# Kernel tuning notes

Hardware: AMD Instinct MI355X
Metric: run time of the kernel (lower is better)

The kernel has to match this reference:

```python
import math
import jax
import jax.numpy as jnp
from jax import lax


D_MODEL = 1024
BATCH = 2
SEQ = 16384
DEPTH = 4

GRID_W = 64
CTX_LEN = 256
N_MIXERS = 3
D_FF = 4 * D_MODEL
NORM_EPS = 1e-6

DN_K_HEADS = 8
DN_V_HEADS = 16
DN_HEAD_K = 128
DN_HEAD_V = 128
DN_GROUP = DN_V_HEADS // DN_K_HEADS
DN_K_DIM = DN_K_HEADS * DN_HEAD_K
DN_V_DIM = DN_V_HEADS * DN_HEAD_V
DN_QKV_DIM = 2 * DN_K_DIM + DN_V_DIM
DN_IN_DIM = DN_QKV_DIM + DN_V_DIM + 4 * DN_V_HEADS
SHORT_CONV = 5
DN_CHUNK = 64

GLA_HEADS = 4
GLA_K_DIM = D_MODEL // 2
GLA_V_DIM = D_MODEL
GLA_HEAD_K = GLA_K_DIM // GLA_HEADS
GLA_HEAD_V = GLA_V_DIM // GLA_HEADS
GLA_GATE_RANK = 16
GLA_GATE_NORMALIZER = 16.0
GLA_IN_DIM = 2 * GLA_K_DIM + 2 * GLA_V_DIM + 2 * GLA_GATE_RANK
GLA_CHUNK = 64

ATTN_Q_HEADS = 8
ATTN_KV_HEADS = 2
ATTN_HEAD_DIM = 128
ATTN_GROUP = ATTN_Q_HEADS // ATTN_KV_HEADS
ATTN_Q_DIM = ATTN_Q_HEADS * ATTN_HEAD_DIM
ATTN_KV_DIM = ATTN_KV_HEADS * ATTN_HEAD_DIM
ATTN_IN_DIM = ATTN_Q_DIM + 2 * ATTN_KV_DIM
Q_BLOCK = 128
ROPE_THETA = 10000.0


F32 = jnp.float32


def rms_norm(x, g):
    xf = x.astype(F32)
    y = xf * lax.rsqrt(jnp.mean(xf * xf, axis=-1, keepdims=True) + NORM_EPS)
    return (y * g.astype(F32)).astype(x.dtype)


def l2_normalize(x):
    xf = x.astype(F32)
    return xf * lax.rsqrt(jnp.sum(xf * xf, axis=-1, keepdims=True) + NORM_EPS)


def modulate(h, shift, scale):
    return h * (1.0 + scale) + shift


def squared_relu_ffn(h, w1, w2):
    return jnp.square(jax.nn.relu(h @ w1)) @ w2


def short_conv(u, w):
    n = u.shape[1]
    pad = SHORT_CONV // 2
    up = jnp.pad(u, ((0, 0), (pad, pad), (0, 0)))
    out = up[:, 0:n] * w[:, 0]
    for tap in range(1, SHORT_CONV):
        out = out + up[:, tap:tap + n] * w[:, tap]
    return out


def to_chunks(t, chunk):
    b, h, n = t.shape[:3]
    t = t.reshape((b, h, n // chunk, chunk) + t.shape[3:])
    return jnp.moveaxis(t, 2, 0)


def from_chunks(t):
    t = jnp.moveaxis(t, 0, 2)
    b, h, nc, chunk = t.shape[:4]
    return t.reshape((b, h, nc * chunk) + t.shape[4:])


def time_flip(t):
    return jnp.flip(t, axis=2)


def identity(t):
    return t


def axial_rope_tables(n_rows):
    row = jnp.repeat(jnp.arange(n_rows), GRID_W).astype(F32)
    col = jnp.tile(jnp.arange(GRID_W), n_rows).astype(F32)
    axis_dim = ATTN_HEAD_DIM // 2
    inv_freq = jnp.power(ROPE_THETA, -jnp.arange(0, axis_dim, 2, dtype=F32) / axis_dim)
    ang_row = row[:, None] * inv_freq
    ang_col = col[:, None] * inv_freq
    return jnp.cos(ang_row), jnp.sin(ang_row), jnp.cos(ang_col), jnp.sin(ang_col)


def rotate_pairs(x, cos, sin):
    x1, x2 = jnp.split(x, 2, axis=-1)
    cs, sn = cos[:, None, :], sin[:, None, :]
    return jnp.concatenate([x1 * cs - x2 * sn, x1 * sn + x2 * cs], axis=-1)


def apply_axial_rope(x, tables):
    cos_r, sin_r, cos_c, sin_c = tables
    xf = x.astype(F32)
    half = ATTN_HEAD_DIM // 2
    y = jnp.concatenate([rotate_pairs(xf[..., :half], cos_r, sin_r),
                         rotate_pairs(xf[..., half:], cos_c, sin_c)], axis=-1)
    return y.astype(x.dtype)


def gated_delta_rule(q, k, v, g, beta, state):
    c = DN_CHUNK
    tri = jnp.tril(jnp.ones((c, c), dtype=bool))
    strict = jnp.tril(jnp.ones((c, c), dtype=bool), -1)
    eye = jnp.eye(c, dtype=F32)

    def step(s, xs):
        qc, kc, vc, gc, bc = xs
        qc = jnp.repeat(qc, DN_GROUP, axis=1)
        kc = jnp.repeat(kc, DN_GROUP, axis=1)
        gcum = jnp.cumsum(gc, axis=-1)
        decay = jnp.exp(jnp.where(tri, gcum[..., :, None] - gcum[..., None, :], -jnp.inf))
        kk = jnp.einsum('bhid,bhjd->bhij', kc, kc)
        m = jnp.where(strict, bc[..., :, None] * kk * decay, 0.0)
        rhs = jnp.concatenate([vc * bc[..., None], kc * (bc * jnp.exp(gcum))[..., None]], axis=-1)
        sol = lax.linalg.triangular_solve(eye + m, rhs, left_side=True, lower=True, unit_diagonal=True)
        u, w = sol[..., :DN_HEAD_V], sol[..., DN_HEAD_V:]
        v_new = u - jnp.einsum('bhid,bhdv->bhiv', w, s)
        a_qk = jnp.einsum('bhid,bhjd->bhij', qc, kc) * decay
        o = (jnp.einsum('bhid,bhdv->bhiv', qc * jnp.exp(gcum)[..., None], s)
             + jnp.einsum('bhij,bhjv->bhiv', a_qk, v_new))
        tail = jnp.exp(gcum[..., -1:] - gcum)
        s = (s * jnp.exp(gcum[..., -1])[..., None, None]
             + jnp.einsum('bhjd,bhjv->bhdv', kc * tail[..., None], v_new))
        return s, o

    xs = (to_chunks(q, c), to_chunks(k, c), to_chunks(v, c), to_chunks(g, c), to_chunks(beta, c))
    state, o = lax.scan(step, state, xs)
    return from_chunks(o), state


def gla_rule(q, k, v, gk, state):
    c = GLA_CHUNK
    tri = jnp.tril(jnp.ones((c, c), dtype=bool))[:, :, None]

    def step(s, xs):
        qc, kc, vc, gc = xs
        bcum = jnp.cumsum(gc, axis=-2)
        rel = jnp.exp(jnp.where(tri, bcum[..., :, None, :] - bcum[..., None, :, :], -jnp.inf))
        a_qk = jnp.einsum('bhid,bhjd,bhijd->bhij', qc, kc, rel)
        o = (jnp.einsum('bhij,bhjv->bhiv', a_qk, vc)
             + jnp.einsum('bhid,bhdv->bhiv', qc * jnp.exp(bcum), s))
        last = bcum[..., -1:, :]
        s = (s * jnp.exp(last[..., 0, :])[..., None]
             + jnp.einsum('bhjd,bhjv->bhdv', kc * jnp.exp(last - bcum), vc))
        return s, o

    xs = (to_chunks(q, c), to_chunks(k, c), to_chunks(v, c), to_chunks(gk, c))
    state, o = lax.scan(step, state, xs)
    return from_chunks(o), state


def deltanet_mixer(hx, hc, w_in, conv_w, a_log, dt_bias, norm_g, w_out, with_ctx_out):
    def project(h):
        bsz, n, _ = h.shape
        p = h @ w_in
        qkv = jax.nn.silu(short_conv(p[..., :DN_QKV_DIM], conv_w))
        z = p[..., DN_QKV_DIM:DN_QKV_DIM + DN_V_DIM]
        ab = p[..., DN_QKV_DIM + DN_V_DIM:].astype(F32)
        q = l2_normalize(qkv[..., :DN_K_DIM].reshape(bsz, n, DN_K_HEADS, DN_HEAD_K)) * DN_HEAD_K ** -0.5
        k = l2_normalize(qkv[..., DN_K_DIM:2 * DN_K_DIM].reshape(bsz, n, DN_K_HEADS, DN_HEAD_K))
        v = qkv[..., 2 * DN_K_DIM:].reshape(bsz, n, DN_V_HEADS, DN_HEAD_V).astype(F32)
        a = ab[..., :2 * DN_V_HEADS].reshape(bsz, n, 2, DN_V_HEADS)
        b = ab[..., 2 * DN_V_HEADS:].reshape(bsz, n, 2, DN_V_HEADS)
        g = -jnp.exp(a_log.astype(F32)) * jax.nn.softplus(a + dt_bias.astype(F32))
        beta = jax.nn.sigmoid(b)
        return (jnp.swapaxes(q, 1, 2), jnp.swapaxes(k, 1, 2), jnp.swapaxes(v, 1, 2),
                jnp.moveaxis(g, 1, -1), jnp.moveaxis(beta, 1, -1), z)

    qx, kx, vx, gx, bx, zx = project(hx)
    qc, kc, vc, gc, bc, zc = project(hc)
    bsz = hx.shape[0]
    out_x, out_c = [], []
    for d in range(2):
        flip = time_flip if d == 1 else identity
        state0 = jnp.zeros((bsz, DN_V_HEADS, DN_HEAD_K, DN_HEAD_V), F32)
        oc, state_c = gated_delta_rule(flip(qc), flip(kc), flip(vc), flip(gc[:, d]), flip(bc[:, d]), state0)
        ox, _ = gated_delta_rule(flip(qx), flip(kx), flip(vx), flip(gx[:, d]), flip(bx[:, d]), state_c)
        out_x.append(flip(ox))
        out_c.append(flip(oc))

    def readout(o, z):
        bsz_, n = z.shape[:2]
        o = rms_norm(jnp.swapaxes(o, 1, 2), norm_g)
        o = o * jax.nn.silu(z.reshape(bsz_, n, DN_V_HEADS, DN_HEAD_V).astype(F32))
        return o.reshape(bsz_, n, DN_V_DIM).astype(z.dtype) @ w_out

    yx = readout(out_x[0] + out_x[1], zx)
    yc = readout(out_c[0] + out_c[1], zc) if with_ctx_out else None
    return yx, yc


def gla_mixer(hx, hc, w_in, gate_w2, gate_b2, norm_g, w_out, with_ctx_out):
    def project(h):
        bsz, n, _ = h.shape
        p = h @ w_in
        q = p[..., :GLA_K_DIM].reshape(bsz, n, GLA_HEADS, GLA_HEAD_K).astype(F32) * GLA_HEAD_K ** -0.5
        k = p[..., GLA_K_DIM:2 * GLA_K_DIM].reshape(bsz, n, GLA_HEADS, GLA_HEAD_K).astype(F32)
        v = p[..., 2 * GLA_K_DIM:2 * GLA_K_DIM + GLA_V_DIM].reshape(bsz, n, GLA_HEADS, GLA_HEAD_V).astype(F32)
        gate = p[..., 2 * GLA_K_DIM + GLA_V_DIM:2 * GLA_K_DIM + 2 * GLA_V_DIM]
        low = p[..., 2 * GLA_K_DIM + 2 * GLA_V_DIM:].reshape(bsz, n, 2, GLA_GATE_RANK)
        logits = jnp.einsum('btdr,drk->btdk', low, gate_w2) + gate_b2
        gk = jax.nn.log_sigmoid(logits.astype(F32)) / GLA_GATE_NORMALIZER
        gk = gk.reshape(bsz, n, 2, GLA_HEADS, GLA_HEAD_K).transpose(0, 2, 3, 1, 4)
        return jnp.swapaxes(q, 1, 2), jnp.swapaxes(k, 1, 2), jnp.swapaxes(v, 1, 2), gk, gate

    qx, kx, vx, gx, zx = project(hx)
    qc, kc, vc, gc, zc = project(hc)
    bsz = hx.shape[0]
    out_x, out_c = [], []
    for d in range(2):
        flip = time_flip if d == 1 else identity
        state0 = jnp.zeros((bsz, GLA_HEADS, GLA_HEAD_K, GLA_HEAD_V), F32)
        oc, state_c = gla_rule(flip(qc), flip(kc), flip(vc), flip(gc[:, d]), state0)
        ox, _ = gla_rule(flip(qx), flip(kx), flip(vx), flip(gx[:, d]), state_c)
        out_x.append(flip(ox))
        out_c.append(flip(oc))

    def readout(o, z):
        bsz_, n = z.shape[:2]
        o = rms_norm(jnp.swapaxes(o, 1, 2), norm_g)
        o = o * jax.nn.silu(z.reshape(bsz_, n, GLA_HEADS, GLA_HEAD_V).astype(F32))
        return o.reshape(bsz_, n, GLA_V_DIM).astype(z.dtype) @ w_out

    yx = readout(out_x[0] + out_x[1], zx)
    yc = readout(out_c[0] + out_c[1], zc) if with_ctx_out else None
    return yx, yc


def attention_mixer(hx, hc, w_in, q_norm_g, k_norm_g, w_out, rope, with_ctx_out):
    def project(h):
        bsz, n, _ = h.shape
# ... rest of the reference not shown
```

## Files before the change

### kernel.hip

```cpp
#include <hip/hip_runtime.h>
#include <hip/hip_bf16.h>
#include <hip/hip_cooperative_groups.h>
#include <cstdio>
#include <cstdint>
namespace cg = cooperative_groups;
__device__ __forceinline__ int opaque_tid() { int t = threadIdx.x; asm volatile("" : "+v"(t)); return t; }
namespace pg8 {
#define PG8_LAS __attribute__((address_space(3)))
typedef unsigned short bf16_t;
typedef short bf16x8 __attribute__((ext_vector_type(8)));
typedef float f32x4 __attribute__((ext_vector_type(4)));
typedef unsigned u32x4 __attribute__((ext_vector_type(4)));
constexpr int BM = 256, BK = 64, HALF = 128, HTB = HALF * BK * 2  , STAGE_BYTES = 8 * HTB, NXCD = 8, WGM = 8;

__host__ __device__ __forceinline__ int lds_byte(int r, int c) { const int st = (r >> 4) * 2 + (c >> 5), rr = r & 15, cc = c & 31, ob = rr * 64 + cc * 2; return st * 1024 + (ob ^ (((ob >> 9) & 1) << 5)); }
__host__ __device__ __forceinline__ void stage_rc(int b, int& R, int& C) { const int st = b / 1024, sb = b % 1024, swz = sb ^ (((sb >> 9) & 1) << 5); R = (st >> 1) * 16 + swz / 64; C = (st & 1) * 32 + (swz % 64) / 2; }
__host__ __device__ __forceinline__ int perm32(int rho) { const int n = rho >> 4, i = rho & 15; return 8 * (i >> 2) + 4 * n + (i & 3); }

struct Unit { int pm, pn; };
struct Gemm { const bf16_t* A; const bf16_t* Bt; int M, N, K; };

struct StaticOrder {
    int nM, nN, nwg, G, c;
    __host__ __device__ void init(int M, int N, int G_, int c_) { nM = M / BM; nN = N / BM; nwg = nM * nN; G = G_; c = c_; }
    __host__ __device__ bool next(int i, Unit& u) const {
        const long L = (long)i * G + c; if (L >= nwg) return false;
        int wgid = (int)L; { const int q = nwg / NXCD, r = nwg % NXCD, xcd = wgid % NXCD, off = wgid / NXCD; wgid = (xcd < r ? xcd * (q + 1) : r * (q + 1) + (xcd - r) * q) + off; }
        const int nig = WGM * nN, gid = wgid / nig, fm = gid * WGM, gsz = (nM - fm) < WGM ? (nM - fm) : WGM;
        u.pm = fm + ((wgid % nig) % gsz); u.pn = (wgid % nig) / gsz; return true;
    }
    __device__ __forceinline__ void a_ready(const Unit&) const {}
    __device__ __forceinline__ void done(const Unit&) const {}
};

__device__ __forceinline__ unsigned cvt_pk_bf16(float lo, float hi) { unsigned r; asm volatile("v_cvt_pk_bf16_f32 %0, %1, %2" : "=v"(r) : "v"(lo), "v"(hi)); return r; }
typedef float f32x2 __attribute__((ext_vector_type(2)));
typedef float f32x2_t __attribute__((ext_vector_type(2))); typedef __bf16 bf16x2_t __attribute__((ext_vector_type(2)));
__device__ __forceinline__ unsigned cvtpk_s(float lo, float hi) { f32x2_t v = {lo, hi}; bf16x2_t b = __builtin_convertvector(v, bf16x2_t); return __builtin_bit_cast(unsigned, b); }
__device__ __forceinline__ float bf_lo(unsigned w) { return __builtin_bit_cast(float, w << 16); }
__device__ __forceinline__ float bf_hi(unsigned w) { return __builtin_bit_cast(float, w & 0xffff0000u); }
__device__ __forceinline__ float silu_f(float z) { return z / (1.f + __expf(-z)); }
struct Epi {
    static constexpr bool PERM = true, AFTER_DRAIN = false;
    int mode;
    bf16_t* O; int ldc;
    int tail_pn; float* F; int ldf, nf;
    const float* rstd; const float* ng;
    const float* src_lat; const float* src_ctx; float* dst_lat; float* dst_ctx; const float* mod; int gidx;
    __device__ __forceinline__ void operator()(const f32x4 (&acc)[2][2][4][2], const Unit& u, int wr, int wc, int fr, int fq) const {
        const int row0 = u.pm * BM + wr * 64 + fr; const int col0 = u.pn * BM + wc * 32 + 8 * fq;
        if (mode <= 1) {
            if (u.pn == tail_pn) {
                const int c0 = wc * 32 + 8 * fq;
#pragma unroll
                for (int ai = 0; ai < 2; ++ai)
#pragma unroll
                    for (int m = 0; m < 4; ++m)
#pragma unroll
                        for (int bj = 0; bj < 2; ++bj) { const int cc = c0 + bj * HALF;
                            if (cc < nf) { float* p = F + (size_t)(row0 + ai * HALF + m * 16) * ldf + cc; *(f32x4*)p = acc[ai][bj][m][0]; *(f32x4*)(p + 4) = acc[ai][bj][m][1]; } }
            } else {
#pragma unroll
                for (int ai = 0; ai < 2; ++ai)
#pragma unroll
                    for (int m = 0; m < 4; ++m) { bf16_t* rowp = O + (size_t)(row0 + ai * HALF + m * 16) * ldc + col0;
#pragma unroll
                        for (int bj = 0; bj < 2; ++bj) { f32x4 v0 = acc[ai][bj][m][0], v1 = acc[ai][bj][m][1];
                            if (mode == 1) {
#pragma unroll
                                for (int e = 0; e < 4; ++e) { float a = fmaxf(v0[e], 0.f), b = fmaxf(v1[e], 0.f); v0[e] = a * a; v1[e] = b * b; } }
                            u32x4 w; w.x = cvtpk_s(v0[0], v0[1]); w.y = cvtpk_s(v0[2], v0[3]); w.z = cvtpk_s(v1[0], v1[1]); w.w = cvtpk_s(v1[2], v1[3]);
                            *(u32x4*)(rowp + bj * HALF) = w; } }
            }
        } else if (mode == 2) {
            const f32x4 g0 = *(const f32x4*)(ng + (col0 & 127)), g1 = *(const f32x4*)(ng + (col0 & 127) + 4);
#pragma unroll
            for (int ai = 0; ai < 2; ++ai)
#pragma unroll
                for (int m = 0; m < 4; ++m) { const int row = row0 + ai * HALF + m * 16; bf16_t* rowp = O + (size_t)row * ldc + col0;
#pragma unroll
                    for (int bj = 0; bj < 2; ++bj) { const float rs = rstd[(size_t)row * 16 + ((col0 + bj * HALF) >> 7)];
                        const u32x4 ov = *(const u32x4*)(rowp + bj * HALF); const f32x4 z0 = acc[ai][bj][m][0], z1 = acc[ai][bj][m][1];
                        float r[8];
                        r[0] = bf_lo(ov.x) * rs * g0[0] * silu_f(z0[0]); r[1] = bf_hi(ov.x) * rs * g0[1] * silu_f(z0[1]);
                        r[2] = bf_lo(ov.y) * rs * g0[2] * silu_f(z0[2]); r[3] = bf_hi(ov.y) * rs * g0[3] * silu_f(z0[3]);
                        r[4] = bf_lo(ov.z) * rs * g1[0] * silu_f(z1[0]); r[5] = bf_hi(ov.z) * rs * g1[1] * silu_f(z1[1]);
                        r[6] = bf_lo(ov.w) * rs * g1[2] * silu_f(z1[2]); r[7] = bf_hi(ov.w) * rs * g1[3] * silu_f(z1[3]);
                        u32x4 w; w.x = cvtpk_s(r[0], r[1]); w.y = cvtpk_s(r[2], r[3]); w.z = cvtpk_s(r[4], r[5]); w.w = cvtpk_s(r[6], r[7]);
                        *(u32x4*)(rowp + bj * HALF) = w; } }
        } else {
            const int mi = u.pm < 64 ? 0 : (u.pm < 128 ? 1 : 2);
            const float* gate = mod + (size_t)mi * 6144 + (size_t)gidx * 1024;
            const bool lat = u.pm < 128;
            const float* sb = lat ? src_lat : src_ctx - (size_t)32768 * 1024; float* db = lat ? dst_lat : dst_ctx - (size_t)32768 * 1024;
#pragma unroll
            for (int bj = 0; bj < 2; ++bj)
#pragma unroll
                for (int n = 0; n < 2; ++n) { const int c = col0 + bj * HALF + 4 * n; const f32x4 gv = *(const f32x4*)(gate + c);
#pragma unroll
                    for (int ai = 0; ai < 2; ++ai)
#pragma unroll
                        for (int m = 0; m < 4; ++m) { const size_t off = (size_t)(row0 + ai * HALF + m * 16) * 1024 + c;
                            const f32x4 s = *(const f32x4*)(sb + off); *(f32x4*)(db + off) = s + gv * acc[ai][bj][m][n]; } }
        }
    }
};
template <class Epi, class Sched, bool ALIGN_EPI = false, bool SP2 = false>
__device__ __forceinline__ void gemm_phase(PG8_LAS unsigned char* lds, const Gemm g, const Sched& S, const Epi& E) {
    const int tid = opaque_tid(), wid = __builtin_amdgcn_readfirstlane(tid >> 6), lane = tid & 63, wr = wid >> 2, wc = wid & 3, fr = lane & 15, fq = lane >> 4;
    const int K = g.K, nt = K / BK;
    unsigned voffA[2], voffB[2];
#pragma unroll
    for (int i = 0; i < 2; ++i) { int R, C; stage_rc(tid * 16 + i * 8192, R, C); const int Rb = Epi::PERM ? ((R & ~31) + perm32(R & 31)) : R;
        voffA[i] = (unsigned)(R * K + C) * 2u; voffB[i] = (unsigned)(Rb * K + C) * 2u; }
    const size_t kstep = (size_t)(BK * 2);
    const size_t hstep = (size_t)HALF * K * 2;
    const size_t tstep = 2 * hstep;
    const unsigned ldsw = (unsigned)wid * 1024u;
    const int aoff = lds_byte(wr * 64 + fr, fq * 8), boff = lds_byte(wc * 32 + fr, fq * 8);
#define PG8_SA(b, h) (((b) * 2 + (h)) * HTB)
#define PG8_SB(b, h) ((4 + (b) * 2 + (h)) * HTB)
#define PG8_STAGE(bufoff, gbase, voff) do { _Pragma("unroll") for (int _i = 0; _i < 2; ++_i) \
        __builtin_amdgcn_global_load_lds((const unsigned*)((const char*)(gbase) + (voff)[_i]), (PG8_LAS unsigned*)(lds + (bufoff) + ldsw + _i * 8192), 16, 0, 0); } while (0)
#define PG8_LDA(dst, b, h) do { _Pragma("unroll") for (int m = 0; m < 4; ++m) _Pragma("unroll") for (int k = 0; k < 2; ++k) dst[m][k] = *(const PG8_LAS bf16x8*)(lds + PG8_SA(b, h) + aoff + m * 2048 + k * 1024); } while (0)
#define PG8_LDB(dst, b, h) do { _Pragma("unroll") for (int n = 0; n < 2; ++n) _Pragma("unroll") for (int k = 0; k < 2; ++k) dst[n][k] = *(const PG8_LAS bf16x8*)(lds + PG8_SB(b, h) + boff + n * 2048 + k * 1024); } while (0)
// ... 881 lines not shown
#pragma unroll
                    for (int v = 0; v < 6; ++v) { const int c = lane + 64 * v, blk = c >> 7, rowc = (c & 127) >> 2, cc = c & 3, br = blk ? 1 : 0, bc = blk == 2 ? 1 : 0;
                        *(LAS u32x4*)(Tb + (32 * br + rowc) * 72 + 32 * bc + 8 * cc) = t6[v]; }
                    { const float gc = gcp, gl = __shfl(gc, 63); sc_beta[lane] = betap; sc_gc[lane] = gc; sc_eg[lane] = __expf(gc); sc_tail[lane] = __expf(gl - gc); if (lane == 0) sc_dl[0] = __expf(gl); }
                    if (j + 1 < 260) {
                        int rb; bool f_; dn_step_rb(j + 1, dir, b, rb, f_);
#pragma unroll
                        for (int v = 0; v < 16; ++v) { const int ip = r0 + 4 * v, i = dir ? 63 - ip : ip; v16[v] = *(const u32x4*)(P + (size_t)(rb * 64 + i) * 4096 + 2048 + vh * 128 + c8); }
                        const bf16_t* tp = TP + (size_t)((rb * 16 + vh) * 2 + dir) * 3072;
#pragma unroll
                        for (int v = 0; v < 6; ++v) t6[v] = *(const u32x4*)(tp + (lane + 64 * v) * 8);
                        const int tl = dir ? 63 - lane : lane; const float* ab = AB + (size_t)(rb * 64 + tl) * 64; gcp = ab[dir * 16 + vh]; betap = ab[32 + dir * 16 + vh];
                    }
                    BAR_LDS();
                }
                {
                    const int lane = opaque_tid() & 63, r0 = lane >> 4, c8 = 8 * (lane & 15);
#pragma unroll 1
                    for (int jj = 258; jj < 260; ++jj) {
                        if (jj == 259) BAR_LDS();
                        LAS bf16_t* Vb = (LAS bf16_t*)(lds + (jj & 1) * DN_DIR + DN_VB);
                        int rbo; bool fo_; dn_step_rb(jj, dir, b, rbo, fo_);
#pragma unroll
                        for (int v = 0; v < 16; ++v) { const int ip_ = r0 + 4 * v, i_ = dir ? 63 - ip_ : ip_;
                            atomic_add_bf16x8(OB + (size_t)(rbo * 64 + i_) * 2048 + vh * 128 + c8, *(const LAS u32x4*)(Vb + ip_ * 128 + c8)); }
                    }
                }
            }
        } else {
            f32x16 S[4];
#pragma unroll
            for (int kt = 0; kt < 4; ++kt)
#pragma unroll
                for (int x = 0; x < 16; ++x) S[kt][x] = 0.f;
            BAR_LDS();
            for (int step = 0; step < 260; ++step) {
                const int lane = opaque_tid() & 63, r = lane & 31, h = lane >> 5;
                LAS unsigned char* base = lds + (step & 1) * DN_DIR;
                LAS bf16_t* Kb = (LAS bf16_t*)(base + DN_KB); LAS bf16_t* Qb = (LAS bf16_t*)(base + DN_QB); LAS bf16_t* Vb = (LAS bf16_t*)(base + DN_VB);
                LAS bf16_t* Tb = (LAS bf16_t*)(base + DN_TB); LAS bf16_t* Ab = (LAS bf16_t*)(base + DN_AB);
                LAS float* sc_beta = (LAS float*)(base + DN_SC); LAS float* sc_eg = sc_beta + 128; LAS float* sc_tail = sc_beta + 192; LAS float* sc_dl = sc_beta + 256;
                int rb; bool f_; dn_step_rb(step, dir, b, rb, f_);
                if (VAR != 2) {
                f32x16 KS[2], QS[2];
#pragma unroll
                for (int mt = 0; mt < 2; ++mt)
#pragma unroll
                    for (int x = 0; x < 16; ++x) { KS[mt][x] = 0.f; QS[mt][x] = 0.f; }
#pragma unroll
                for (int ks = 0; ks < 8; ++ks) {
                    const bf16x8 sp = pack_step(S[ks >> 1], ks & 1);
#pragma unroll
                    for (int mt = 0; mt < 2; ++mt) { KS[mt] = MFMA32(frag_perm(Kb, 136, 32 * mt + r, ks, h), sp, KS[mt]); QS[mt] = MFMA32(frag_perm(Qb, 136, 32 * mt + r, ks, h), sp, QS[mt]); }
                    if (ks & 1) __builtin_amdgcn_sched_barrier(0);
                }
#pragma unroll
                for (int mt = 0; mt < 2; ++mt)
#pragma unroll
                    for (int x = 0; x < 16; ++x) { const int i = 32 * mt + crow(x, h);
                        KS[mt][x] = sc_beta[i] * (bf2f(Vb[i * 128 + 32 * w + r]) - sc_eg[i] * KS[mt][x]); }
                __builtin_amdgcn_sched_barrier(0);
                bf16x8 Xp[4];
#pragma unroll
                for (int ks = 0; ks < 4; ++ks) Xp[ks] = pack_step(KS[ks >> 1], ks & 1);
                f32x16 VN[2];
#pragma unroll
                for (int mt = 0; mt < 2; ++mt) {
#pragma unroll
                    for (int x = 0; x < 16; ++x) VN[mt][x] = 0.f;
#pragma unroll
                    for (int ks = 0; ks < 4; ++ks) if (ks < 2 * mt + 2) VN[mt] = MFMA32(frag_perm(Tb, 72, 32 * mt + r, ks, h), Xp[ks], VN[mt]);
                }
                __builtin_amdgcn_sched_barrier(0);
                bf16x8 VNp[4];
#pragma unroll
                for (int ks = 0; ks < 4; ++ks) VNp[ks] = pack_step(VN[ks >> 1], ks & 1);
#pragma unroll
                for (int mt = 0; mt < 2; ++mt) {
#pragma unroll
                    for (int x = 0; x < 16; ++x) QS[mt][x] *= sc_eg[32 * mt + crow(x, h)];
#pragma unroll
                    for (int ks = 0; ks < 4; ++ks) if (ks < 2 * mt + 2) QS[mt] = MFMA32(frag_perm(Ab, 72, 32 * mt + r, ks, h), VNp[ks], QS[mt]);
                }
                __builtin_amdgcn_sched_barrier(0);
#pragma unroll
                for (int mt = 0; mt < 2; ++mt)
#pragma unroll
                    for (int x = 0; x < 16; ++x) Vb[(32 * mt + crow(x, h)) * 128 + 32 * w + r] = f2bf(QS[mt][x]);
                __builtin_amdgcn_sched_barrier(0);
#pragma unroll
                for (int mt = 0; mt < 2; ++mt)
#pragma unroll
                    for (int x = 0; x < 16; ++x) VN[mt][x] *= sc_tail[32 * mt + crow(x, h)];
#pragma unroll
                for (int ks = 0; ks < 4; ++ks) VNp[ks] = pack_step(VN[ks >> 1], ks & 1);
                __builtin_amdgcn_sched_barrier(0);
                const float dl = sc_dl[0];
#pragma unroll
                for (int kt = 0; kt < 4; ++kt)
#pragma unroll
                    for (int x = 0; x < 16; ++x) S[kt][x] *= dl;
#pragma unroll
                for (int ks = 0; ks < 4; ++ks) {
#pragma unroll
                    for (int kt = 0; kt < 4; ++kt) S[kt] = MFMA32(frag_tr(Kb, 136, 32 * kt, ks, lane), VNp[ks], S[kt]);
                    __builtin_amdgcn_sched_barrier(0);
                }
                }
                BAR_LDS();
            }
        }
    }
}
__device__ __forceinline__ void gla_scan3(LAS unsigned char* lds, bf16_t* P  , const bf16_t* QM, const bf16_t* KM, const bf16_t* AQ, const float* EL, bf16_t* OB  ) {
    const int tid0 = opaque_tid(), wv = __builtin_amdgcn_readfirstlane(tid0 >> 6), role = wv >> 2, w = wv & 3;
    for (int unit = blockIdx.x; unit < 32; unit += gridDim.x) {
        const int b = unit >> 4, head = (unit >> 2) & 3, hf = (unit >> 1) & 1, dir = unit & 1;
        __syncthreads();
        if (role == 1) {
            GlPre pre;
            { int rb0; bool f0; dn_step_rb(0, dir, b, rb0, f0); gl_prefetch(pre, P, QM, KM, AQ, EL, rb0, dir, head, hf, opaque_tid() & 255); }
            for (int j = 0; j < 260; ++j) {
                const int t = opaque_tid() & 255;
                LAS unsigned char* base = lds + (j & 1) * GL_DIR;
                LAS bf16_t* Qm = (LAS bf16_t*)(base + GL_QM); LAS bf16_t* Km = (LAS bf16_t*)(base + GL_KM); LAS bf16_t* Vb = (LAS bf16_t*)(base + GL_VB); LAS bf16_t* Ab = (LAS bf16_t*)(base + GL_AB);
                LAS float* el = (LAS float*)(base + GL_EL);
                const int r0 = t >> 4, c8 = 8 * (t & 15);
#pragma unroll
                for (int v = 0; v < 4; ++v) { const int i = r0 + 16 * v, ip = dir ? 63 - i : i;
                    *(LAS u32x4*)(Qm + i * 136 + c8) = pre.q4[v]; *(LAS u32x4*)(Km + i * 136 + c8) = pre.k4[v]; *(LAS u32x4*)(Vb + ip * 136 + c8) = pre.v4[v]; }
                { const int c = t, row = c >> 3, cc = c & 7; *(LAS u32x4*)(Ab + row * 72 + 8 * cc) = pre.a0; }
                { const int c = 256 + t, row = c >> 3, cc = c & 7; *(LAS u32x4*)(Ab + row * 72 + 8 * cc) = pre.a1; }
                if (t < 128) el[t] = __expf(pre.elv);
                if (j + 1 < 260) { int rbn; bool fn; dn_step_rb(j + 1, dir, b, rbn, fn); gl_prefetch(pre, P, QM, KM, AQ, EL, rbn, dir, head, hf, t); }
                BAR_LDS();
            }
            BAR_LDS();
        } else {
            f32x16 S[4];
#pragma unroll
            for (int kt = 0; kt < 4; ++kt)
#pragma unroll
                for (int x = 0; x < 16; ++x) S[kt][x] = 0.f;
            BAR_LDS();
            for (int step = 0; step < 260; ++step) {
                const int lane = opaque_tid() & 63, r = lane & 31, h = lane >> 5;
                LAS unsigned char* base = lds + (step & 1) * GL_DIR;
                LAS bf16_t* Qm = (LAS bf16_t*)(base + GL_QM); LAS bf16_t* Km = (LAS bf16_t*)(base + GL_KM); LAS bf16_t* Vb = (LAS bf16_t*)(base + GL_VB); LAS bf16_t* Ab = (LAS bf16_t*)(base + GL_AB);
                LAS float* el = (LAS float*)(base + GL_EL);
                int rb; bool f_; dn_step_rb(step, dir, b, rb, f_);
#pragma unroll
                for (int kt = 0; kt < 4; ++kt)
#pragma unroll
                    for (int x = 0; x < 16; ++x) S[kt][x] *= el[32 * kt + crow(x, h)];
                bf16x8 Vf[4];
#pragma unroll
                for (int ks = 0; ks < 4; ++ks) Vf[ks] = frag_tr(Vb, 136, 32 * w, ks, lane);
                f32x16 O[2];
#pragma unroll
                for (int mt = 0; mt < 2; ++mt) {
#pragma unroll
                    for (int x = 0; x < 16; ++x) O[mt][x] = 0.f;
#pragma unroll
                    for (int ks = 0; ks < 4; ++ks) if (ks < 2 * mt + 2) O[mt] = MFMA32(frag_perm(Ab, 72, 32 * mt + r, ks, h), Vf[ks], O[mt]);
                }
                __builtin_amdgcn_sched_barrier(0);
#pragma unroll
                for (int ks = 0; ks < 8; ++ks) {
                    const bf16x8 sp = pack_step(S[ks >> 1], ks & 1);
#pragma unroll
                    for (int mt = 0; mt < 2; ++mt) O[mt] = MFMA32(frag_perm(Qm, 136, 32 * mt + r, ks, h), sp, O[mt]);
                    if (ks & 1) __builtin_amdgcn_sched_barrier(0);
                }
#pragma unroll
                for (int mt = 0; mt < 2; ++mt)
#pragma unroll
                    for (int x = 0; x < 16; ++x) Vb[(32 * mt + crow(x, h)) * 136 + 32 * w + r] = f2bf(O[mt][x]);
                __builtin_amdgcn_sched_barrier(0);
#pragma unroll
                for (int ks = 0; ks < 4; ++ks) {
#pragma unroll
                    for (int kt = 0; kt < 4; ++kt) S[kt] = MFMA32(frag_tr(Km, 136, 32 * kt, ks, lane), Vf[ks], S[kt]);
                    __builtin_amdgcn_sched_barrier(0);
                }
                asm volatile("s_waitcnt lgkmcnt(0)" ::: "memory");
                {
                    const int rr_ = lane >> 2, c8_ = 8 * (lane & 3);
#pragma unroll
                    for (int v = 0; v < 4; ++v) { const int ip_ = rr_ + 16 * v, i_ = dir ? 63 - ip_ : ip_; const int oc_ = head * 256 + hf * 128 + 32 * w + c8_;
                        bf16_t* dst_ = dir ? P + (size_t)(rb * 64 + i_) * 3072 + oc_ : OB + (size_t)(rb * 64 + i_) * 1024 + oc_;
                        *(u32x4*)dst_ = *(const LAS u32x4*)(Vb + ip_ * 136 + 32 * w + c8_); }
                }
                BAR_LDS();
            }
        }
    }
}
#define XB_TMO      128
#define XB_XCNT(j)  (256  + 64 * (j))
#define XB_XSUB(j)  (1280 + 64 * (j))
#define XB_XGEN(j)  (2304 + 64 * (j))
#define XB_TOP      3328
#define XB_TOPGEN   3392
#define XCD_BAR_WORDS 3456
#define XB_SPIN_CAP (1u << 18)

__device__ __forceinline__ unsigned xb_ld(unsigned* p)              { return __hip_atomic_load(p, __ATOMIC_RELAXED, __HIP_MEMORY_SCOPE_AGENT); }
__device__ __forceinline__ unsigned xb_add(unsigned* p, unsigned v) { return __hip_atomic_fetch_add(p, v, __ATOMIC_RELAXED, __HIP_MEMORY_SCOPE_AGENT); }
__device__ __forceinline__ unsigned xb_xcc_id() { return (unsigned)__builtin_amdgcn_s_getreg((3 << 11) | 20) & 0xFu; }
#define XB_SPIN(cond, bar) do { unsigned _sp = 0; while (cond) { __builtin_amdgcn_s_sleep(1); \
    if ((++_sp & 255u) == 0u) { if (xb_ld(&(bar)[XB_TMO])) break; if (_sp > XB_SPIN_CAP) { atomicAdd(&(bar)[XB_TMO], 1u); break; } } } } while (0)

struct XcdBarrier {
    unsigned* bar; unsigned x;
    volatile LAS unsigned* st;
};

__device__ __forceinline__ XcdBarrier xcd_barrier_post(unsigned* bar, volatile LAS unsigned* st) {
    XcdBarrier b; b.bar = bar; b.x = xb_xcc_id(); b.st = st;
    if (threadIdx.x == 0) (void)xb_add(&bar[XB_XCNT(b.x)], 1u);
    return b;
}
__device__ __forceinline__ void xcd_barrier_complete(unsigned* bar, unsigned x, unsigned& nloc, unsigned& nx) {
    const unsigned G = gridDim.x * gridDim.y * gridDim.z;
    unsigned sum, cnt, mine, sp = 0u;
    for (;;) {
        sum = 0u; cnt = 0u; mine = 0u;
#pragma unroll
        for (unsigned j = 0; j < 16; ++j) { const unsigned c = xb_ld(&bar[XB_XCNT(j)]); sum += c; cnt += (c > 0u) ? 1u : 0u; mine = (j == x) ? c : mine; }
        if (sum == G) break;
        __builtin_amdgcn_s_sleep(1);
        if ((++sp & 255u) == 0u) { if (xb_ld(&bar[XB_TMO])) break; if (sp > XB_SPIN_CAP) { atomicAdd(&bar[XB_TMO], 1u); break; } }
    }
    nloc = mine > 0u ? mine : 1u; nx = cnt > 0u ? cnt : 1u;
}

__device__ __forceinline__ void xcd_barrier(const XcdBarrier& b) {
    asm volatile("s_waitcnt vmcnt(0)" ::: "memory");
    __syncthreads();
    if (threadIdx.x == 0) {
        unsigned* bar = b.bar;
        __builtin_amdgcn_s_waitcnt(0);
        unsigned nloc = b.st[0], nx = b.st[1];
        if (nloc == 0u) { xcd_barrier_complete(bar, b.x, nloc, nx); b.st[0] = nloc; b.st[1] = nx; }
        const unsigned old = xb_add(&bar[XB_XSUB(b.x)], 1u);
        const unsigned gen = old / nloc;
        if (old + 1u == (gen + 1u) * nloc) {
            __builtin_amdgcn_fence(__ATOMIC_RELEASE, "agent");
            asm volatile("s_waitcnt vmcnt(0)" ::: "memory");
            const unsigned og = xb_add(&bar[XB_TOP], 1u);
            const unsigned tg = og / nx;
            if (og + 1u == (tg + 1u) * nx) xb_add(&bar[XB_TOPGEN], 1u);
            else XB_SPIN(xb_ld(&bar[XB_TOPGEN]) == tg, bar);
            __builtin_amdgcn_fence(__ATOMIC_ACQUIRE, "agent");
            xb_add(&bar[XB_XGEN(b.x)], 1u);
            asm volatile("s_waitcnt vmcnt(0)" ::: "memory");
        } else {
            XB_SPIN(xb_ld(&bar[XB_XGEN(b.x)]) == gen, bar);
            __builtin_amdgcn_fence(__ATOMIC_ACQUIRE, "agent");
            asm volatile("s_waitcnt vmcnt(0)" ::: "memory");
        }
    }
    __syncthreads();
}

#define DUP_DN 0
#define DN_VARIANT 0
#define DN_VAR_PARITY0 0
#define DUP_GLA 0
#define DUP_ATT 0
#define DUP_GIN 0
#define DUP_FFN1 0
constexpr unsigned long long pack_ops(const int* ops, int n) { unsigned long long v = 0; for (int i = 0; i < n; ++i) v |= (unsigned long long)ops[i] << (5 * i); return v; }
struct OpList { unsigned long long code; int n; };
constexpr OpList make_list(int mix) {
    int ops[16] = {}; int n = 0;
    ops[n++] = OP_PREP; ops[n++] = OP_GEMM_IN; if (DUP_GIN && mix != 0) ops[n++] = OP_GEMM_IN;
    if (mix == 0) { ops[n++] = OP_DNHALO; ops[n++] = OP_DNCONV; ops[n++] = OP_DNT; ops[n++] = OP_DNSCAN; if (DUP_DN) ops[n++] = OP_DNSCAN; ops[n++] = OP_DNREDO; ops[n++] = OP_GEMM_Z; }
    else if (mix == 1) { ops[n++] = OP_GLAPREP; ops[n++] = OP_GLASCAN; ops[n++] = OP_GLAGATE; }
    else { ops[n++] = OP_QKROPE; ops[n++] = OP_ATTN; if (DUP_ATT) ops[n++] = OP_ATTN; }
    ops[n++] = OP_GEMM_OUT; ops[n++] = OP_NORM2; ops[n++] = OP_FFN1; if (DUP_FFN1 && mix != 0) ops[n++] = OP_FFN1; ops[n++] = OP_FFN2;
    return OpList{pack_ops(ops, n), n};
}
constexpr OpList L_DN = make_list(0), L_GL = make_list(1), L_AT = make_list(2);
constexpr int NPHASE = 1 + 2 * L_DN.n + L_GL.n + L_AT.n;
__device__ __forceinline__ void decode_phase(int ph, int& layer, int& op) {
    if (ph == 0) { layer = 0; op = OP_MOD; return; }
    int p = ph - 1;
    if (p < L_DN.n) { layer = 0; op = (int)((L_DN.code >> (5 * p)) & 31ull); return; } p -= L_DN.n;
    if (p < L_GL.n) { layer = 1; op = (int)((L_GL.code >> (5 * p)) & 31ull); return; } p -= L_GL.n;
    if (p < L_AT.n) { layer = 2; op = (int)((L_AT.code >> (5 * p)) & 31ull); return; } p -= L_AT.n;
    layer = 3; op = (int)((L_DN.code >> (5 * p)) & 31ull);
}

__global__ void __launch_bounds__(512, 2) mega(Args args) {
    extern __shared__ __attribute__((aligned(16))) unsigned char lds_raw[];
    LAS unsigned char* lds = (LAS unsigned char*)lds_raw;
    cg::grid_group grid = cg::this_grid();
    volatile LAS unsigned* xb_st = (volatile LAS unsigned*)(lds + LDS_BYTES - 64);
    if (threadIdx.x < 2) xb_st[threadIdx.x] = 0u;
    __syncthreads();
    const XcdBarrier xbar = xcd_barrier_post((unsigned*)(args.ws + WS_BAR), xb_st);
    const int G = gridDim.x, NGW = G * 8;
    unsigned char* ws = args.ws;
    const float* x_in = args.in[0]; const float* c_in = args.in[1]; const float* ctx_in = args.in[2]; const float* cctx_in = args.in[3];
    const float* ada_w = args.in[4]; const float* ada_b = args.in[5]; const float* norm_mix_g = args.in[6]; const float* norm_ffn_g = args.in[7];
    const float* ffn_w1 = args.in[8]; const float* ffn_w2 = args.in[9];
    float* MOD = (float*)(ws + WS_MOD); float* CTXC = (float*)(ws + WS_CTX); bf16_t* H = (bf16_t*)(ws + WS_H); float* ABF = (float*)(ws + WS_AB); float* RSTD = (float*)(ws + WS_RSTD);
    bf16_t* PB = (bf16_t*)(ws + WS_P); float* out = args.out;

    for (int ph = args.ph_lo; ph < args.ph_hi; ++ph) {
        int layer, op; decode_phase(ph, layer, op);
        const int mix = layer % 3, slot = layer / 3;
        const float* modl = MOD + (size_t)layer * 3 * 6144;
        const float* xl = layer == 0 ? x_in : out; const float* xc = layer == 0 ? ctx_in : CTXC;
        if (op == OP_MOD) {
            const int tid = opaque_tid(), lane = tid & 63, wave = __builtin_amdgcn_readfirstlane(tid >> 6); const int gw = blockIdx.x * 8 + wave; (void)lane; (void)gw; (void)tid;
            LAS float* sl = (LAS float*)lds; LAS float* red = sl + 3 * 1024;
            for (int e = tid; e < 3 * 1024; e += 512) { const float v = e < 2048 ? c_in[e] : cctx_in[e - 2048]; sl[e] = silu_f(v); }
            __syncthreads();
            for (int item = blockIdx.x; item < 4 * 96; item += G) {
                const int ly = item / 96, col = (item % 96) * 64 + lane;
                const float* wp = ada_w + ((size_t)ly * 1024 + 128 * wave) * 6144 + col;
                float a0 = 0.f, a1 = 0.f, a2 = 0.f;
#pragma unroll 8
                for (int k = 0; k < 128; ++k) { const float wv = wp[(size_t)k * 6144]; const int kk = 128 * wave + k; a0 += sl[kk] * wv; a1 += sl[1024 + kk] * wv; a2 += sl[2048 + kk] * wv; }
                red[(wave * 3 + 0) * 64 + lane] = a0; red[(wave * 3 + 1) * 64 + lane] = a1; red[(wave * 3 + 2) * 64 + lane] = a2;
                __syncthreads();
                if (tid < 192) { const int m = tid >> 6; float s = ada_b[(size_t)ly * 6144 + col];
#pragma unroll
                    for (int w2 = 0; w2 < 8; ++w2) s += red[(w2 * 3 + m) * 64 + lane];
// ... 8 lines not shown
            if (mix == 0) {
                const float* w_in = args.in[10] + (size_t)slot * 1024 * 6208; const float* w_out = args.in[15] + (size_t)slot * 2048 * 1024;
                transpose_mat(w_in, 6208, 0, 4096, 1024, wtA, 0, scr, gw, NGW, lane);
                transpose_mat(w_in, 6208, 6144, 64, 1024, wtA, 4096, scr, gw, NGW, lane);
                for (size_t e = (size_t)blockIdx.x * 512 + tid; e < (size_t)192 * 1024 * 2 / 16; e += (size_t)G * 512) ((u32x4*)(wtA + (size_t)4160 * 1024))[e] = zv;
            } else if (mix == 1) {
                const float* w_in = args.in[16]; const float* w_out = args.in[20];
                transpose_mat(w_in, 3104, 0, 3104, 1024, wtA, 0, scr, gw, NGW, lane);
                for (size_t e = (size_t)blockIdx.x * 512 + tid; e < (size_t)224 * 1024 * 2 / 16; e += (size_t)G * 512) ((u32x4*)(wtA + (size_t)3104 * 1024))[e] = zv;
                transpose_mat(w_out, 1024, 0, 1024, 1024, wtO, 0, scr, gw, NGW, lane);
            } else {
                const float* w_in = args.in[21]; const float* w_out = args.in[24];
                transpose_mat(w_in, 1536, 0, 1536, 1024, wtA, 0, scr, gw, NGW, lane);
                transpose_mat(w_out, 1024, 0, 1024, 1024, wtO, 0, scr, gw, NGW, lane);
            }
            if (mix != 0) {
                transpose_mat(ffn_w1 + (size_t)layer * 1024 * 4096, 4096, 0, 4096, 1024, wt1, 0, scr, gw, NGW, lane);
                transpose_mat(ffn_w2 + (size_t)layer * 4096 * 1024, 1024, 0, 1024, 4096, wt2, 0, scr, gw, NGW, lane);
            }
            normmod_rows(xl, xc, norm_mix_g + (size_t)layer * 1024, modl, 0, H, gw, NGW, lane);
        } else if (op == OP_DNREDO) {
            const int tid = opaque_tid(), lane = tid & 63, wave = __builtin_amdgcn_readfirstlane(tid >> 6); const int gw = blockIdx.x * 8 + wave; (void)lane; (void)gw; (void)tid;
            LAS float* scr = (LAS float*)(lds + wave * 16384);
            const float* w_in = args.in[10] + (size_t)slot * 1024 * 6208; const float* w_out = args.in[15] + (size_t)slot * 2048 * 1024;
            transpose_mat(w_in, 6208, 4096, 2048, 1024, (bf16_t*)(ws + WT_Z), 0, scr, gw, NGW, lane);
            transpose_mat(w_out, 1024, 0, 1024, 2048, (bf16_t*)(ws + WT_O), 0, scr, gw, NGW, lane);
            transpose_mat(ffn_w1 + (size_t)layer * 1024 * 4096, 4096, 0, 4096, 1024, (bf16_t*)(ws + WT_1), 0, scr, gw, NGW, lane);
            transpose_mat(ffn_w2 + (size_t)layer * 4096 * 1024, 1024, 0, 1024, 4096, (bf16_t*)(ws + WT_2), 0, scr, gw, NGW, lane);
            normmod_rows(xl, xc, norm_mix_g + (size_t)layer * 1024, modl, 0, H, gw, NGW, lane);
            const bf16_t* OB = (const bf16_t*)(ws + WS_O);
            for (int row = gw; row < MROWS; row += NGW) {
                const u32x4* p = (const u32x4*)(OB + (size_t)row * 2048 + 32 * lane); float ss = 0.f;
#pragma unroll
                for (int v = 0; v < 4; ++v) { const u32x4 q = p[v]; const float a0 = bf_lo(q.x), a1 = bf_hi(q.x), a2 = bf_lo(q.y), a3 = bf_hi(q.y), a4 = bf_lo(q.z), a5 = bf_hi(q.z), a6 = bf_lo(q.w), a7 = bf_hi(q.w);
                    ss += (a0 * a0 + a1 * a1) + (a2 * a2 + a3 * a3) + (a4 * a4 + a5 * a5) + (a6 * a6 + a7 * a7); }
                ss += __shfl_xor(ss, 1); ss += __shfl_xor(ss, 2);
                if ((lane & 3) == 0) RSTD[(size_t)row * 16 + (lane >> 2)] = rsqrtf(ss * (1.f / 128.f) + EPS);
            }
        } else if (op == OP_DNHALO) {
            dn_halo_phase(PB, (bf16_t*)(ws + WS_HALO), G);
        } else if (op == OP_DNCONV) {
            dn_conv_phase(PB, (const bf16_t*)(ws + WS_HALO), args.in[11] + (size_t)slot * 4096 * 5, G);
        } else if (op == OP_DNT) {
            dn_t_phase(lds, PB, ABF, (bf16_t*)(ws + WS_TP), args.in[12] + (size_t)slot * 32, args.in[13] + (size_t)slot * 32, G);
            {
                unsigned z0 = 0u; asm volatile("" : "+v"(z0)); const u32x4 zv = (u32x4){z0, z0, z0, z0}; u32x4* zp = (u32x4*)(ws + WS_O);
                for (size_t e = (size_t)blockIdx.x * 512 + opaque_tid(); e < (size_t)MROWS * 2048 * 2 / 16; e += (size_t)G * 512) zp[e] = zv;
            }
        } else if (op == OP_NORM2) {
            const int tid = opaque_tid(), lane = tid & 63, wave = __builtin_amdgcn_readfirstlane(tid >> 6); const int gw = blockIdx.x * 8 + wave; (void)lane; (void)gw; (void)tid;
            normmod_rows(out, CTXC, norm_ffn_g + (size_t)layer * 1024, modl, 3, H, gw, NGW, lane);
        } else if (op == OP_GEMM_IN || op == OP_GEMM_Z || op == OP_GEMM_OUT || op == OP_FFN1 || op == OP_FFN2) {
            pg8::Gemm g; pg8::Epi E;
            E.mode = 0; E.O = PB; E.ldc = 4096; E.tail_pn = -1; E.F = ABF; E.ldf = 64; E.nf = 64; E.rstd = RSTD; E.ng = args.in[14] + (size_t)slot * 128;
            E.src_lat = xl; E.src_ctx = xc; E.dst_lat = out; E.dst_ctx = CTXC; E.mod = modl; E.gidx = 2;
            g.M = (layer == 3 && op != OP_GEMM_IN) ? NLAT : MROWS; g.A = H; g.K = 1024;
            bf16_t* OBUF = (bf16_t*)(ws + (mix == 1 ? WS_OGLA : WS_O));
            if (op == OP_GEMM_IN) {
                g.Bt = (const bf16_t*)(ws + WT_A);
                if (mix == 0) { g.N = 4352; E.ldc = 4096; E.tail_pn = 16; E.ldf = 64; E.nf = 64; }
                else if (mix == 1) { g.N = 3328; E.ldc = 3072; E.tail_pn = 12; E.ldf = 32; E.nf = 32; }
                else { g.N = 1536; E.ldc = 1536; }
            } else if (op == OP_GEMM_Z) {
                g.Bt = (const bf16_t*)(ws + WT_Z); g.N = 2048; E.mode = 2; E.O = OBUF; E.ldc = 2048;
            } else if (op == OP_GEMM_OUT) {
                g.A = OBUF; g.K = mix == 0 ? 2048 : 1024; g.Bt = (const bf16_t*)(ws + WT_O); g.N = 1024; E.mode = 3; E.gidx = 2;
            } else if (op == OP_FFN1) {
                g.Bt = (const bf16_t*)(ws + WT_1); g.N = 4096; E.mode = 1; E.ldc = 4096;
            } else {
                g.A = PB; g.K = 4096; g.Bt = (const bf16_t*)(ws + WT_2); g.N = 1024; E.mode = 3; E.gidx = 5; E.src_lat = out; E.src_ctx = CTXC;
            }
            pg8::StaticOrder S; S.init(g.M, g.N, G, (int)blockIdx.x);
#ifndef NO_GEMM
            pg8::gemm_phase<pg8::Epi, pg8::StaticOrder, true, true>(lds, g, S, E);
#endif
        } else if (op == OP_DNSCAN) {
#ifndef NO_DN
            if (DN_VARIANT && (ph & 1) == 0) dn_scan3<DN_VARIANT>(lds, PB, ABF, (const bf16_t*)(ws + WS_TP), (bf16_t*)(ws + WS_O)); else dn_scan3<0>(lds, PB, ABF, (const bf16_t*)(ws + WS_TP), (bf16_t*)(ws + WS_O));
#endif
        } else if (op == OP_GLAPREP) {
            gla_prep_phase(lds, PB, ABF, args.in[17], args.in[18], (bf16_t*)(ws + WS_QM), (bf16_t*)(ws + WS_KM), (bf16_t*)(ws + WS_AQ), (float*)(ws + WS_EL), G);
        } else if (op == OP_GLASCAN) {
#ifndef NO_GLA
            gla_scan3(lds, PB, (const bf16_t*)(ws + WS_QM), (const bf16_t*)(ws + WS_KM), (const bf16_t*)(ws + WS_AQ), (const float*)(ws + WS_EL), (bf16_t*)(ws + WS_OGLA));
#endif
        } else if (op == OP_GLAGATE) {
            const int tid = opaque_tid(), lane = tid & 63, wave = __builtin_amdgcn_readfirstlane(tid >> 6); const int gw = blockIdx.x * 8 + wave; (void)lane; (void)gw; (void)tid;
            bf16_t* OB = (bf16_t*)(ws + WS_OGLA); const float* ng = args.in[19];
            for (int row = gw; row < MROWS; row += NGW) {
                u32x4* p = (u32x4*)(OB + (size_t)row * 1024 + 16 * lane); const u32x4* gp = (const u32x4*)(PB + (size_t)row * 3072 + 2048 + 16 * lane); const u32x4* pb2 = (const u32x4*)(PB + (size_t)row * 3072 + 16 * lane);
                float o[16], z[16]; float ss = 0.f;
#pragma unroll
                for (int v = 0; v < 2; ++v) { const u32x4 q = p[v], gq = gp[v], q2 = pb2[v];
                    o[8 * v + 0] = bf_lo(q.x) + bf_lo(q2.x); o[8 * v + 1] = bf_hi(q.x) + bf_hi(q2.x); o[8 * v + 2] = bf_lo(q.y) + bf_lo(q2.y); o[8 * v + 3] = bf_hi(q.y) + bf_hi(q2.y); o[8 * v + 4] = bf_lo(q.z) + bf_lo(q2.z); o[8 * v + 5] = bf_hi(q.z) + bf_hi(q2.z); o[8 * v + 6] = bf_lo(q.w) + bf_lo(q2.w); o[8 * v + 7] = bf_hi(q.w) + bf_hi(q2.w);
                    z[8 * v + 0] = bf_lo(gq.x); z[8 * v + 1] = bf_hi(gq.x); z[8 * v + 2] = bf_lo(gq.y); z[8 * v + 3] = bf_hi(gq.y); z[8 * v + 4] = bf_lo(gq.z); z[8 * v + 5] = bf_hi(gq.z); z[8 * v + 6] = bf_lo(gq.w); z[8 * v + 7] = bf_hi(gq.w); }
#pragma unroll
                for (int e = 0; e < 16; ++e) ss += o[e] * o[e];
                ss += __shfl_xor(ss, 1); ss += __shfl_xor(ss, 2); ss += __shfl_xor(ss, 4); ss += __shfl_xor(ss, 8);
                const float rs = rsqrtf(ss * (1.f / 256.f) + EPS); const int cb = (16 * lane) & 255;
#pragma unroll
                for (int v = 0; v < 2; ++v) { float rr[8];
#pragma unroll
                    for (int e = 0; e < 8; ++e) rr[e] = o[8 * v + e] * rs * ng[cb + 8 * v + e] * silu_f(z[8 * v + e]);
                    u32x4 wv; wv.x = cvtpk_s(rr[0], rr[1]); wv.y = cvtpk_s(rr[2], rr[3]); wv.z = cvtpk_s(rr[4], rr[5]); wv.w = cvtpk_s(rr[6], rr[7]); p[v] = wv; }
            }
        } else if (op == OP_QKROPE) {
            const int tid = opaque_tid(), lane = tid & 63, wave = __builtin_amdgcn_readfirstlane(tid >> 6); const int gw = blockIdx.x * 8 + wave; (void)lane; (void)gw; (void)tid;
            bf16_t* QR = (bf16_t*)(ws + WS_QR); bf16_t* KR = (bf16_t*)(ws + WS_KR); bf16_t* VR = (bf16_t*)(ws + WS_VR);
            const float* qg = args.in[22]; const float* kg = args.in[23];
            const int hf = lane >> 5, j = lane & 31, e1 = 64 * hf + j, e2 = e1 + 32;
            const float inv_freq = exp2f(-(float)(2 * j) * (1.f / 64.f) * 13.287712379549449f);
            const float gq1 = qg[e1], gq2 = qg[e2], gk1 = kg[e1], gk2 = kg[e2];
            for (int row = gw; row < MROWS; row += NGW) {
// ... 64 lines not shown
```

Before: 11.86 ms.

## Fuse DeltaNet halo gather into input GEMM epilogue and vectorize scan scale loads

Result: no change. 11.79 ms (-0.6%).

```diff
diff --git a/kernel.hip b/kernel.hip
--- a/kernel.hip
+++ b/kernel.hip
@@ -45,6 +45,7 @@
     int mode;
     bf16_t* O; int ldc;
     int tail_pn; float* F; int ldf, nf;
+    bf16_t* halo;
     const float* rstd; const float* ng;
     const float* src_lat; const float* src_ctx; float* dst_lat; float* dst_ctx; const float* mod; int gidx;
     __device__ __forceinline__ void operator()(const f32x4 (&acc)[2][2][4][2], const Unit& u, int wr, int wc, int fr, int fq) const {
@@ -70,7 +71,9 @@
 #pragma unroll
                                 for (int e = 0; e < 4; ++e) { float a = fmaxf(v0[e], 0.f), b = fmaxf(v1[e], 0.f); v0[e] = a * a; v1[e] = b * b; } }
                             u32x4 w; w.x = cvtpk_s(v0[0], v0[1]); w.y = cvtpk_s(v0[2], v0[3]); w.z = cvtpk_s(v1[0], v1[1]); w.w = cvtpk_s(v1[2], v1[3]);
-                            *(u32x4*)(rowp + bj * HALF) = w; } }
+                            *(u32x4*)(rowp + bj * HALF) = w;
+                            if (halo && ((m == 0 && fr < 2) || (m == 3 && fr >= 14))) { const int row = row0 + ai * HALF + m * 16; const int j = m == 0 ? fr : fr - 12;
+                                *(u32x4*)(halo + ((size_t)(row >> 6) * 4 + j) * ldc + col0 + bj * HALF) = w; } } }
             }
         } else if (mode == 2) {
             const f32x4 g0 = *(const f32x4*)(ng + (col0 & 127)), g1 = *(const f32x4*)(ng + (col0 & 127) + 4);
@@ -1058,14 +1061,14 @@
                     const bf16x8 sp = pack_step(S[ks >> 1], ks & 1);
 #pragma unroll
                     for (int mt = 0; mt < 2; ++mt) { KS[mt] = MFMA32(frag_perm(Kb, 136, 32 * mt + r, ks, h), sp, KS[mt]); QS[mt] = MFMA32(frag_perm(Qb, 136, 32 * mt + r, ks, h), sp, QS[mt]); }
-                    if (ks & 1) __builtin_amdgcn_sched_barrier(0);
                 }
 #pragma unroll
                 for (int mt = 0; mt < 2; ++mt)
 #pragma unroll
-                    for (int x = 0; x < 16; ++x) { const int i = 32 * mt + crow(x, h);
-                        KS[mt][x] = sc_beta[i] * (bf2f(Vb[i * 128 + 32 * w + r]) - sc_eg[i] * KS[mt][x]); }
-                __builtin_amdgcn_sched_barrier(0);
+                    for (int g4 = 0; g4 < 4; ++g4) { const int i0 = 32 * mt + 8 * g4 + 4 * h;
+                        const f32x4 bv = *(const LAS f32x4*)(sc_beta + i0), ev = *(const LAS f32x4*)(sc_eg + i0);
+#pragma unroll
+                        for (int e = 0; e < 4; ++e) { const int x = 4 * g4 + e; KS[mt][x] = bv[e] * (bf2f(Vb[(i0 + e) * 128 + 32 * w + r]) - ev[e] * KS[mt][x]); } }
                 bf16x8 Xp[4];
 #pragma unroll
                 for (int ks = 0; ks < 4; ++ks) Xp[ks] = pack_step(KS[ks >> 1], ks & 1);
@@ -1077,30 +1080,30 @@
 #pragma unroll
                     for (int ks = 0; ks < 4; ++ks) if (ks < 2 * mt + 2) VN[mt] = MFMA32(frag_perm(Tb, 72, 32 * mt + r, ks, h), Xp[ks], VN[mt]);
                 }
-                __builtin_amdgcn_sched_barrier(0);
                 bf16x8 VNp[4];
 #pragma unroll
                 for (int ks = 0; ks < 4; ++ks) VNp[ks] = pack_step(VN[ks >> 1], ks & 1);
 #pragma unroll
                 for (int mt = 0; mt < 2; ++mt) {
 #pragma unroll
-                    for (int x = 0; x < 16; ++x) QS[mt][x] *= sc_eg[32 * mt + crow(x, h)];
+                    for (int g4 = 0; g4 < 4; ++g4) { const f32x4 ev = *(const LAS f32x4*)(sc_eg + 32 * mt + 8 * g4 + 4 * h);
+#pragma unroll
+                        for (int e = 0; e < 4; ++e) QS[mt][4 * g4 + e] *= ev[e]; }
 #pragma unroll
                     for (int ks = 0; ks < 4; ++ks) if (ks < 2 * mt + 2) QS[mt] = MFMA32(frag_perm(Ab, 72, 32 * mt + r, ks, h), VNp[ks], QS[mt]);
                 }
-                __builtin_amdgcn_sched_barrier(0);
 #pragma unroll
                 for (int mt = 0; mt < 2; ++mt)
 #pragma unroll
                     for (int x = 0; x < 16; ++x) Vb[(32 * mt + crow(x, h)) * 128 + 32 * w + r] = f2bf(QS[mt][x]);
-                __builtin_amdgcn_sched_barrier(0);
 #pragma unroll
                 for (int mt = 0; mt < 2; ++mt)
 #pragma unroll
-                    for (int x = 0; x < 16; ++x) VN[mt][x] *= sc_tail[32 * mt + crow(x, h)];
+                    for (int g4 = 0; g4 < 4; ++g4) { const f32x4 tv = *(const LAS f32x4*)(sc_tail + 32 * mt + 8 * g4 + 4 * h);
+#pragma unroll
+                        for (int e = 0; e < 4; ++e) VN[mt][4 * g4 + e] *= tv[e]; }
 #pragma unroll
                 for (int ks = 0; ks < 4; ++ks) VNp[ks] = pack_step(VN[ks >> 1], ks & 1);
-                __builtin_amdgcn_sched_barrier(0);
                 const float dl = sc_dl[0];
 #pragma unroll
                 for (int kt = 0; kt < 4; ++kt)
@@ -1110,7 +1113,6 @@
                 for (int ks = 0; ks < 4; ++ks) {
 #pragma unroll
                     for (int kt = 0; kt < 4; ++kt) S[kt] = MFMA32(frag_tr(Kb, 136, 32 * kt, ks, lane), VNp[ks], S[kt]);
-                    __builtin_amdgcn_sched_barrier(0);
                 }
                 }
                 BAR_LDS();
@@ -1158,7 +1160,9 @@
 #pragma unroll
                 for (int kt = 0; kt < 4; ++kt)
 #pragma unroll
-                    for (int x = 0; x < 16; ++x) S[kt][x] *= el[32 * kt + crow(x, h)];
+                    for (int g4 = 0; g4 < 4; ++g4) { const f32x4 ev = *(const LAS f32x4*)(el + 32 * kt + 8 * g4 + 4 * h);
+#pragma unroll
+                        for (int e = 0; e < 4; ++e) S[kt][4 * g4 + e] *= ev[e]; }
                 bf16x8 Vf[4];
 #pragma unroll
                 for (int ks = 0; ks < 4; ++ks) Vf[ks] = frag_tr(Vb, 136, 32 * w, ks, lane);
@@ -1209,7 +1213,7 @@
 #define XB_TOP      3328
 #define XB_TOPGEN   3392
 #define XCD_BAR_WORDS 3456
-#define XB_SPIN_CAP (1u << 18)
+#define XB_SPIN_CAP (1u << 23)
 
 __device__ __forceinline__ unsigned xb_ld(unsigned* p)              { return __hip_atomic_load(p, __ATOMIC_RELAXED, __HIP_MEMORY_SCOPE_AGENT); }
 __device__ __forceinline__ unsigned xb_add(unsigned* p, unsigned v) { return __hip_atomic_fetch_add(p, v, __ATOMIC_RELAXED, __HIP_MEMORY_SCOPE_AGENT); }
@@ -1282,7 +1286,7 @@
 constexpr OpList make_list(int mix) {
     int ops[16] = {}; int n = 0;
     ops[n++] = OP_PREP; ops[n++] = OP_GEMM_IN; if (DUP_GIN && mix != 0) ops[n++] = OP_GEMM_IN;
-    if (mix == 0) { ops[n++] = OP_DNHALO; ops[n++] = OP_DNCONV; ops[n++] = OP_DNT; ops[n++] = OP_DNSCAN; if (DUP_DN) ops[n++] = OP_DNSCAN; ops[n++] = OP_DNREDO; ops[n++] = OP_GEMM_Z; }
+    if (mix == 0) { ops[n++] = OP_DNCONV; ops[n++] = OP_DNT; ops[n++] = OP_DNSCAN; if (DUP_DN) ops[n++] = OP_DNSCAN; ops[n++] = OP_DNREDO; ops[n++] = OP_GEMM_Z; }
     else if (mix == 1) { ops[n++] = OP_GLAPREP; ops[n++] = OP_GLASCAN; ops[n++] = OP_GLAGATE; }
     else { ops[n++] = OP_QKROPE; ops[n++] = OP_ATTN; if (DUP_ATT) ops[n++] = OP_ATTN; }
     ops[n++] = OP_GEMM_OUT; ops[n++] = OP_NORM2; ops[n++] = OP_FFN1; if (DUP_FFN1 && mix != 0) ops[n++] = OP_FFN1; ops[n++] = OP_FFN2;
@@ -1397,13 +1401,13 @@
             normmod_rows(out, CTXC, norm_ffn_g + (size_t)layer * 1024, modl, 3, H, gw, NGW, lane);
         } else if (op == OP_GEMM_IN || op == OP_GEMM_Z || op == OP_GEMM_OUT || op == OP_FFN1 || op == OP_FFN2) {
             pg8::Gemm g; pg8::Epi E;
-            E.mode = 0; E.O = PB; E.ldc = 4096; E.tail_pn = -1; E.F = ABF; E.ldf = 64; E.nf = 64; E.rstd = RSTD; E.ng = args.in[14] + (size_t)slot * 128;
+            E.mode = 0; E.O = PB; E.ldc = 4096; E.tail_pn = -1; E.halo = nullptr; E.F = ABF; E.ldf = 64; E.nf = 64; E.rstd = RSTD; E.ng = args.in[14] + (size_t)slot * 128;
             E.src_lat = xl; E.src_ctx = xc; E.dst_lat = out; E.dst_ctx = CTXC; E.mod = modl; E.gidx = 2;
             g.M = (layer == 3 && op != OP_GEMM_IN) ? NLAT : MROWS; g.A = H; g.K = 1024;
             bf16_t* OBUF = (bf16_t*)(ws + (mix == 1 ? WS_OGLA : WS_O));
             if (op == OP_GEMM_IN) {
                 g.Bt = (const bf16_t*)(ws + WT_A);
-                if (mix == 0) { g.N = 4352; E.ldc = 4096; E.tail_pn = 16; E.ldf = 64; E.nf = 64; }
+                if (mix == 0) { g.N = 4352; E.ldc = 4096; E.tail_pn = 16; E.ldf = 64; E.nf = 64; E.halo = (bf16_t*)(ws + WS_HALO); }
                 else if (mix == 1) { g.N = 3328; E.ldc = 3072; E.tail_pn = 12; E.ldf = 32; E.nf = 32; }
                 else { g.N = 1536; E.ldc = 1536; }
             } else if (op == OP_GEMM_Z) {
```
